# Optimization experiments

Hardware: AMD Instinct MI355X
Metric: run time of the kernel (lower is better)

The kernel has to match this reference:

```python
"""Two-layer hybrid bidirectional encoder trunk with parallel head groups.

Each layer applies three sandwich-normalised residual sub-layers:
  1. Parallel token mixing. One combined input projection of the RMS-normalised
     stream is split column-wise into three head groups: a multi-scale centred
     pooling mixer (PoolFormer style), a chunked spatial-gating unit (gMLP
     style) and a 2-D Fourier mixer (FNet style). Group outputs are
     concatenated and sent through one output projection.
  2. Cross-attention (4 heads) from every token into 256 memory tokens.
  3. Dense SwiGLU channel mixer.
Every sub-layer is RMSNorm -> f -> RMSNorm, and the post-norm output is added
to the residual stream.

Inputs:  x   (BATCH, SEQ, D_MODEL) float32
         mem (BATCH, MEM_LEN, D_MODEL) float32
         per-layer parameters stacked along a leading DEPTH axis.
Output:  (BATCH, SEQ, D_MODEL)
"""
import jax, jax.numpy as jnp
from jax import lax

D_MODEL = 1024
BATCH = 4
SEQ = 8192
DEPTH = 2

MIX_WIDTH = D_MODEL
POOL_WINDOWS = (2, 4, 8, 16)
POOL_GROUPS = len(POOL_WINDOWS)
POOL_WIDTH = D_MODEL // 4
POOL_GROUP_DIM = POOL_WIDTH // POOL_GROUPS
SGU_CHUNK = 128
SGU_HEADS = 4
SGU_WIDTH = D_MODEL // 2
SGU_HEAD_DIM = SGU_WIDTH // SGU_HEADS
FNET_HEADS = 4
FNET_WIDTH = D_MODEL // 4
FNET_HEAD_DIM = FNET_WIDTH // FNET_HEADS
IN_PROJ_WIDTH = POOL_WIDTH + 2 * SGU_WIDTH + FNET_WIDTH
MEM_LEN = 256
XA_HEADS = 4
XA_HEAD_DIM = D_MODEL // XA_HEADS
FFN_HIDDEN = -(-8 * D_MODEL // (3 * 256)) * 256
RMS_EPS = 1e-6
LN_EPS = 1e-5


def _rmsnorm(x, g):
    xf = x.astype(jnp.float32)
    y = xf * lax.rsqrt(jnp.mean(xf * xf, axis=-1, keepdims=True) + RMS_EPS)
    return (y * g.astype(jnp.float32)).astype(x.dtype)


def _layernorm(x, g):
    xf = x.astype(jnp.float32)
    mu = jnp.mean(xf, axis=-1, keepdims=True)
    xc = xf - mu
    y = xc * lax.rsqrt(jnp.mean(xc * xc, axis=-1, keepdims=True) + LN_EPS)
    return (y * g.astype(jnp.float32)).astype(x.dtype)


def _pool_mixer(xa, w, scale):
    """Centred multi-scale average pooling minus identity.
    xa (B,S,POOL_WIDTH); w (G,Cg,Cg); scale (POOL_WIDTH,)."""
    b, s, _ = xa.shape
    xf = xa.astype(jnp.float32)
    csum = jnp.concatenate(
        [jnp.zeros((b, 1, POOL_WIDTH), jnp.float32), lax.cumsum(xf, axis=1)], axis=1)
    t = jnp.arange(s)
    pooled = []
    for g, win in enumerate(POOL_WINDOWS):
        left = win // 2
        right = win - 1 - left
        lo = jnp.clip(t - left, 0, s - 1)
        hi = jnp.clip(t + right, 0, s - 1)
        cg = csum[..., g * POOL_GROUP_DIM:(g + 1) * POOL_GROUP_DIM]
        window_sum = jnp.take(cg, hi + 1, axis=1) - jnp.take(cg, lo, axis=1)
        count = (hi - lo + 1).astype(jnp.float32)[None, :, None]
        pooled.append(window_sum / count)
    pooled = jnp.stack(pooled, axis=2)
    diff = (pooled - xf.reshape(b, s, POOL_GROUPS, POOL_GROUP_DIM)).astype(xa.dtype)
    y = jnp.einsum('bsgc,gcd->bsgd', diff, w).reshape(b, s, POOL_WIDTH)
    return y * scale


def _spatial_gating(u, v, v_gain, w_s, b_s):
    """u * (W_s v + b) with per-head 128x128 position mixing inside chunks of 128.
    u, v (B,S,SGU_WIDTH); w_s (H,P,P); b_s (H,P)."""
    b, s, _ = u.shape
    v = _layernorm(v, v_gain)
    vc = v.reshape(b, s // SGU_CHUNK, SGU_CHUNK, SGU_HEADS, SGU_HEAD_DIM)
    mixed = jnp.einsum('hpq,bnqhc->bnphc', w_s, vc) + jnp.transpose(b_s)[None, None, :, :, None]
    return u * mixed.reshape(b, s, SGU_WIDTH)


def _fourier_mixer(xc, w):
    """Real part of the orthonormal 2-D DFT over (positions, head channels), then a
    per-head linear map. xc (B,S,FNET_WIDTH); w (H,C,C)."""
    b, s, _ = xc.shape
    xh = xc.astype(jnp.float32).reshape(b, s, FNET_HEADS, FNET_HEAD_DIM)
    f = jnp.fft.fftn(xh, axes=(1, 3), norm='ortho').real.astype(xc.dtype)
    return jnp.einsum('bshc,hcd->bshd', f, w).reshape(b, s, FNET_WIDTH)


def _memory_attention(h, m, wq, wk, wv, wo):
    """Bidirectional multi-head cross-attention from tokens h (B,S,D) into memory m (B,M,D)."""
    b, s, _ = h.shape
    q = (h @ wq).reshape(b, s, XA_HEADS, XA_HEAD_DIM)
    k = (m @ wk).reshape(b, MEM_LEN, XA_HEADS, XA_HEAD_DIM)
    v = (m @ wv).reshape(b, MEM_LEN, XA_HEADS, XA_HEAD_DIM)
    scores = jnp.einsum('bshd,bmhd->bhsm', q, k).astype(jnp.float32) * (XA_HEAD_DIM ** -0.5)
    p = jax.nn.softmax(scores, axis=-1).astype(h.dtype)
    o = jnp.einsum('bhsm,bmhd->bshd', p, v).reshape(b, s, D_MODEL)
    return o @ wo


def _swiglu(h, wg, wu, wd):
    return (jax.nn.silu(h @ wg) * (h @ wu)) @ wd


def setup_inputs(seed: int = 0) -> dict:
    key = jax.random.key(seed)
    ks = jax.random.split(key, 32)
    L, D = DEPTH, D_MODEL

    def nrm(k, shape, fan_in):
        return jax.random.normal(k, shape, jnp.float32) * (fan_in ** -0.5)

    def gain(k, shape):
        return 1.0 + 0.05 * jax.random.normal(k, shape, jnp.float32)

    return {
        "x": jax.random.normal(ks[0], (BATCH, SEQ, D), jnp.float32),
        "mem": jax.random.normal(ks[1], (BATCH, MEM_LEN, D), jnp.float32),
        "ln_mix_pre": gain(ks[2], (L, D)),
        "w_in": nrm(ks[3], (L, D, IN_PROJ_WIDTH), D),
        "pool_w": nrm(ks[4], (L, POOL_GROUPS, POOL_GROUP_DIM, POOL_GROUP_DIM), POOL_GROUP_DIM),
        "pool_scale": gain(ks[5], (L, POOL_WIDTH)),
        "sgu_norm": gain(ks[6], (L, SGU_WIDTH)),
        "sgu_w": nrm(ks[7], (L, SGU_HEADS, SGU_CHUNK, SGU_CHUNK), SGU_CHUNK),
        "sgu_b": gain(ks[8], (L, SGU_HEADS, SGU_CHUNK)),
        "fnet_w": nrm(ks[9], (L, FNET_HEADS, FNET_HEAD_DIM, FNET_HEAD_DIM), FNET_HEAD_DIM),
        "w_out": nrm(ks[10], (L, MIX_WIDTH, D), MIX_WIDTH),
        "ln_mix_post": gain(ks[11], (L, D)),
        "ln_xa_pre": gain(ks[12], (L, D)),
        "ln_mem": gain(ks[13], (L, D)),
        "xa_wq": nrm(ks[14], (L, D, D), D),
        "xa_wk": nrm(ks[15], (L, D, D), D),
        "xa_wv": nrm(ks[16], (L, D, D), D),
        "xa_wo": nrm(ks[17], (L, D, D), D),
        "ln_xa_post": gain(ks[18], (L, D)),
        "ln_ffn_pre": gain(ks[19], (L, D)),
        "ffn_wg": nrm(ks[20], (L, D, FFN_HIDDEN), D),
        "ffn_wu": nrm(ks[21], (L, D, FFN_HIDDEN), D),
        "ffn_wd": nrm(ks[22], (L, FFN_HIDDEN, D), FFN_HIDDEN),
        "ln_ffn_post": gain(ks[23], (L, D)),
    }


def reference(x, mem, ln_mix_pre, w_in, pool_w, pool_scale, sgu_norm, sgu_w, sgu_b,
              fnet_w, w_out, ln_mix_post, ln_xa_pre, ln_mem, xa_wq, xa_wk, xa_wv,
              xa_wo, ln_xa_post, ln_ffn_pre, ffn_wg, ffn_wu, ffn_wd, ln_ffn_post):
    s_a = POOL_WIDTH
    s_u = s_a + SGU_WIDTH
    s_v = s_u + SGU_WIDTH
    for l in range(DEPTH):
        h = _rmsnorm(x, ln_mix_pre[l])
        z = h @ w_in[l]
        za = z[..., :s_a]
        zu = z[..., s_a:s_u]
        zv = z[..., s_u:s_v]
        zc = z[..., s_v:]
        ya = _pool_mixer(za, pool_w[l], pool_scale[l])
        yb = _spatial_gating(zu, zv, sgu_norm[l], sgu_w[l], sgu_b[l])
        yc = _fourier_mixer(zc, fnet_w[l])
        y = jnp.concatenate([ya, yb, yc], axis=-1) @ w_out[l]
        x = x + _rmsnorm(y, ln_mix_post[l])
        m = _rmsnorm(mem, ln_mem[l])
        h = _rmsnorm(x, ln_xa_pre[l])
        y = _memory_attention(h, m, xa_wq[l], xa_wk[l], xa_wv[l], xa_wo[l])
        x = x + _rmsnorm(y, ln_xa_post[l])
        h = _rmsnorm(x, ln_ffn_pre[l])
        y = _swiglu(h, ffn_wg[l], ffn_wu[l], ffn_wd[l])
        x = x + _rmsnorm(y, ln_ffn_post[l])
    return x
```

## Files before the change

kernel.hip:

```cpp
#include <hip/hip_runtime.h>
#include <hip/hip_cooperative_groups.h>
#include <cstdio>
#include <cstdint>
namespace cg = cooperative_groups;

#ifndef MK_PER_PHASE
#define MK_PER_PHASE 0
#endif

#ifndef DBG_MASK
#define DBG_MASK 0xFFFFFFFFu
#endif
#define DBG(b) ((DBG_MASK >> (b)) & 1u)
#define LAS __attribute__((address_space(3)))
typedef unsigned short bf16_t;
typedef short bf16x8 __attribute__((ext_vector_type(8)));
typedef float f32x4 __attribute__((ext_vector_type(4)));
typedef float f32x2 __attribute__((ext_vector_type(2)));
typedef unsigned u32x4 __attribute__((ext_vector_type(4)));
typedef unsigned u32x2 __attribute__((ext_vector_type(2)));

constexpr int NB = 4, SEQ = 8192, DM = 1024, MT = NB * SEQ, NL = 2;
constexpr int NZ = 1792;
constexpr int FF = 2816, FF2 = 5632;
constexpr int MROWS = 1024;
constexpr float RMS_EPS = 1e-6f, LN_EPS = 1e-5f;

constexpr size_t MiB = 1u << 20;
constexpr size_t WS_F1 = 0, WS_F2 = 64 * 1024, WS_TWC = 192 * 1024, WS_TWS = 224 * 1024, WS_RSMEM = 256 * 1024;
constexpr size_t WS_RS = 1 * MiB, WS_MEMB = 2 * MiB, WS_KB = 4 * MiB, WS_VT = 8 * MiB;
constexpr size_t WS_W = 16 * MiB, W_LAYER = 32 * MiB;
constexpr size_t W_IN = 0, W_OUT = 4 * MiB, W_Q = 6 * MiB, W_K = 8 * MiB, W_V = 10 * MiB, W_O = 12 * MiB, W_GU = 14 * MiB, W_D = 25 * MiB, W_SGU = 31 * MiB;
constexpr size_t WS_XB = 80 * MiB, WS_Y = 144 * MiB, WS_R = 208 * MiB;
constexpr size_t R_Z = 0, R_CAT = 112 * MiB, R_A1 = 176 * MiB, R_A2 = 208 * MiB;
constexpr size_t R_Q = 0, R_P = 64 * MiB;
constexpr size_t R_ACT = 0;
constexpr size_t WS_END = 448 * MiB;

constexpr int LDS_BYTES = 147456;
constexpr int XCH_OFF = 131072;

__device__ __forceinline__ unsigned f2bf(float f) { unsigned u = __builtin_bit_cast(unsigned, f); return (u + 0x7fffu + ((u >> 16) & 1u)) >> 16; }
__device__ __forceinline__ unsigned pk2(float lo, float hi) { return f2bf(lo) | (f2bf(hi) << 16); }
__device__ __forceinline__ float bflo(unsigned w) { return __builtin_bit_cast(float, w << 16); }
__device__ __forceinline__ float bfhi(unsigned w) { return __builtin_bit_cast(float, w & 0xffff0000u); }
__device__ __forceinline__ unsigned cvt_pk_bf16(float lo, float hi) { unsigned r; asm volatile("v_cvt_pk_bf16_f32 %0, %1, %2" : "=v"(r) : "v"(lo), "v"(hi)); return r; }
__device__ __forceinline__ float wave_sum(float v) {
#pragma unroll
    for (int o = 1; o < 64; o <<= 1) v += __shfl_xor(v, o);
    return v;
}
#define LDS_WAIT() asm volatile("s_waitcnt lgkmcnt(0)" ::: "memory")

namespace pg8 {
#define PG8_LAS __attribute__((address_space(3)))
constexpr int BM = 256, BK = 64, HALF = 128, HTB = HALF * BK * 2  , STAGE_BYTES = 8 * HTB, NXCD = 8, WGM = 8;

__host__ __device__ __forceinline__ int lds_byte(int r, int c) { const int st = (r >> 4) * 2 + (c >> 5), rr = r & 15, cc = c & 31, ob = rr * 64 + cc * 2; return st * 1024 + (ob ^ (((ob >> 9) & 1) << 5)); }
__host__ __device__ __forceinline__ void stage_rc(int b, int& R, int& C) { const int st = b / 1024, sb = b % 1024, swz = sb ^ (((sb >> 9) & 1) << 5); R = (st >> 1) * 16 + swz / 64; C = (st & 1) * 32 + (swz % 64) / 2; }
__host__ __device__ __forceinline__ int perm32(int rho) { const int n = rho >> 4, i = rho & 15; return 8 * (i >> 2) + 4 * n + (i & 3); }

struct Unit { int pm, pn; };
struct Gemm { const bf16_t* A; const bf16_t* Bt; int lda, ldb, K, nM, nN, b_div; long a_pm, a_pn, b_pn, b_pq; };
__device__ __forceinline__ Gemm mk_gemm(const bf16_t* A, int lda, const bf16_t* Bt, int ldb, int K, int nM, int nN) {
    Gemm g; g.A = A; g.Bt = Bt; g.lda = lda; g.ldb = ldb; g.K = K; g.nM = nM; g.nN = nN; g.b_div = 1;
    g.a_pm = 512L * lda; g.a_pn = 0; g.b_pn = 512L * ldb; g.b_pq = 0; return g;
}

struct StaticOrder {
    int nM, nN, nwg, G, c;
    __host__ __device__ void init(int nM_, int nN_, int G_, int c_) { nM = nM_; nN = nN_; nwg = nM * nN; G = G_; c = c_; }
    __host__ __device__ bool next(int i, Unit& u) const {
        const long L = (long)i * G + c; if (L >= nwg) return false;
        int wgid = (int)L; { const int q = nwg / NXCD, r = nwg % NXCD, xcd = wgid % NXCD, off = wgid / NXCD; wgid = (xcd < r ? xcd * (q + 1) : r * (q + 1) + (xcd - r) * q) + off; }
        const int nig = WGM * nN, gid = wgid / nig, fm = gid * WGM, gsz = (nM - fm) < WGM ? (nM - fm) : WGM;
        u.pm = fm + ((wgid % nig) % gsz); u.pn = (wgid % nig) / gsz; return true;
    }
};

typedef f32x4 Acc[2][2][4][2];

__device__ __forceinline__ u32x4 pack8(f32x4 v0, f32x4 v1) { u32x4 w; w.x = cvt_pk_bf16(v0[0], v0[1]); w.y = cvt_pk_bf16(v0[2], v0[3]); w.z = cvt_pk_bf16(v1[0], v1[1]); w.w = cvt_pk_bf16(v1[2], v1[3]); return w; }

struct EpiRow {
    static constexpr bool PERM = true;
    bf16_t* O; int ldc; const float* rs;
    __device__ __forceinline__ void operator()(Acc& acc, const Unit& u, int wr, int wc, int fr, int fq, int ui) const {
        asm volatile("" : "+v"(fr), "+v"(fq));
        const int row0 = u.pm * BM + wr * 64 + fr, col0 = u.pn * BM + wc * 32 + 8 * fq;
#pragma unroll
        for (int ai = 0; ai < 2; ++ai)
#pragma unroll
            for (int m = 0; m < 4; ++m) { const int row = row0 + ai * HALF + m * 16; const float s = rs ? rs[row] : 1.f; bf16_t* rowp = O + (size_t)row * ldc + col0;
#pragma unroll
                for (int bj = 0; bj < 2; ++bj) *(u32x4*)(rowp + bj * HALF) = pack8(acc[ai][bj][m][0] * s, acc[ai][bj][m][1] * s); }
    }
};
// ... 20 lines not shown
    static constexpr bool PERM = true;
    bf16_t* O; int ldc; const float* rs;
    __device__ __forceinline__ void operator()(Acc& acc, const Unit& u, int wr, int wc, int fr, int fq, int ui) const {
        asm volatile("" : "+v"(fr), "+v"(fq));
        const int row0 = u.pm * BM + wr * 64 + fr, col0 = u.pn * HALF + wc * 32 + 8 * fq;
#pragma unroll
        for (int ai = 0; ai < 2; ++ai)
#pragma unroll
            for (int m = 0; m < 4; ++m) { const int row = row0 + ai * HALF + m * 16; const float s = rs[row];
                f32x4 o[2];
#pragma unroll
                for (int n = 0; n < 2; ++n) { const f32x4 g = acc[ai][0][m][n] * s, up = acc[ai][1][m][n] * s;
#pragma unroll
                    for (int i = 0; i < 4; ++i) o[n][i] = g[i] * __builtin_amdgcn_rcpf(1.f + __expf(-g[i])) * up[i]; }
                *(u32x4*)(O + (size_t)row * ldc + col0) = pack8(o[0], o[1]); }
    }
};
struct EpiSoftmax {
    static constexpr bool PERM = true;
    bf16_t* P; int ldc; PG8_LAS unsigned char* xl;
    __device__ __forceinline__ void operator()(Acc& acc, const Unit& u, int wr, int wc, int fr, int fq, int ui) const {
        asm volatile("" : "+v"(fr), "+v"(fq));
        PG8_LAS f32x2* X = (PG8_LAS f32x2*)(xl + (ui & 1) * 8192);
        float lm[2][4];
#pragma unroll
        for (int ai = 0; ai < 2; ++ai)
#pragma unroll
            for (int m = 0; m < 4; ++m) {
                float mx = -3.0e38f;
#pragma unroll
                for (int bj = 0; bj < 2; ++bj)
#pragma unroll
                    for (int n = 0; n < 2; ++n) { const f32x4 v = acc[ai][bj][m][n]; mx = fmaxf(mx, fmaxf(fmaxf(v[0], v[1]), fmaxf(v[2], v[3]))); }
                mx = fmaxf(mx, __shfl_xor(mx, 16)); mx = fmaxf(mx, __shfl_xor(mx, 32));
                float s = 0.f;
#pragma unroll
                for (int bj = 0; bj < 2; ++bj)
#pragma unroll
                    for (int n = 0; n < 2; ++n) { f32x4 v = acc[ai][bj][m][n];
#pragma unroll
                        for (int i = 0; i < 4; ++i) { v[i] = __expf(v[i] - mx); s += v[i]; }
                        acc[ai][bj][m][n] = v; }
                s += __shfl_xor(s, 16); s += __shfl_xor(s, 32);
                if (fq == 0) X[(ai * HALF + wr * 64 + m * 16 + fr) * 4 + wc] = (f32x2){mx, s};
                lm[ai][m] = mx;
            }
        asm volatile("s_waitcnt lgkmcnt(0)" ::: "memory"); __builtin_amdgcn_s_barrier(); asm volatile("" ::: "memory");
#pragma unroll
        for (int ai = 0; ai < 2; ++ai)
#pragma unroll
            for (int m = 0; m < 4; ++m) { const int r = ai * HALF + wr * 64 + m * 16 + fr;
                const f32x2 e0 = X[r * 4 + 0], e1 = X[r * 4 + 1], e2 = X[r * 4 + 2], e3 = X[r * 4 + 3];
                const float gm = fmaxf(fmaxf(e0.x, e1.x), fmaxf(e2.x, e3.x));
                const float tot = e0.y * __expf(e0.x - gm) + e1.y * __expf(e1.x - gm) + e2.y * __expf(e2.x - gm) + e3.y * __expf(e3.x - gm);
                const float f = __expf(lm[ai][m] - gm) / tot;
                bf16_t* rowp = P + (size_t)(u.pm * BM + r) * ldc + u.pn * BM + wc * 32 + 8 * fq;
#pragma unroll
                for (int bj = 0; bj < 2; ++bj) *(u32x4*)(rowp + bj * HALF) = pack8(acc[ai][bj][m][0] * f, acc[ai][bj][m][1] * f); }
    }
};
struct EpiFFT1 {
    static constexpr bool PERM = true;
    bf16_t* A2; const float* twc_; const float* tws_;
    __device__ __forceinline__ void operator()(Acc& acc, const Unit& u, int wr, int wc, int fr, int fq, int ui) const {
        asm volatile("" : "+v"(fr), "+v"(fq));
        if (wr != 0) return;
        const float* twc = twc_; const float* tws = tws_;
        asm volatile("" : "+s"(twc), "+s"(tws));
        const int s20 = wc * 32 + 8 * fq;
#pragma unroll
        for (int m = 0; m < 4; ++m) { const int k1 = 16 * m + fr;
#pragma unroll
            for (int n = 0; n < 2; ++n) { const f32x4 c4 = *(const f32x4*)(twc + k1 * 128 + s20 + 4 * n), s4 = *(const f32x4*)(tws + k1 * 128 + s20 + 4 * n);
#pragma unroll
                for (int bj = 0; bj < 2; ++bj) { const f32x4 tr = acc[0][bj][m][n], ti = acc[1][bj][m][n]; acc[0][bj][m][n] = tr * c4 + ti * s4; acc[1][bj][m][n] = ti * c4 - tr * s4; } }
#pragma unroll
            for (int bj = 0; bj < 2; ++bj) { const int bc = u.pn * 2 + bj, b = bc >> 8, c = bc & 255;
                bf16_t* dst = A2 + ((size_t)((b * 64 + k1) * 256 + c)) * 256 + s20;
                *(u32x4*)dst = pack8(acc[0][bj][m][0], acc[0][bj][m][1]);
                *(u32x4*)(dst + 128) = pack8(acc[1][bj][m][0], acc[1][bj][m][1]); } }
    }
};
struct EpiFFT2 {
    static constexpr bool PERM = true;
    bf16_t* cat;
    __device__ __forceinline__ void operator()(Acc& acc, const Unit& u, int wr, int wc, int fr, int fq, int ui) const {
        asm volatile("" : "+v"(fr), "+v"(fq));
        const int b = u.pn >> 6, k1 = u.pn & 63;
#pragma unroll
        for (int m = 0; m < 4; ++m) { const int k2 = 64 * wr + 16 * m + fr; const size_t token = (size_t)b * SEQ + k1 + 64 * k2;
            bf16_t* rowp = cat + token * DM + 768 + wc * 32 + 8 * fq;
#pragma unroll
            for (int bj = 0; bj < 2; ++bj) *(u32x4*)(rowp + bj * HALF) = pack8(acc[0][bj][m][0], acc[0][bj][m][1]); }
    }
};

template <class Epi>
__device__ __forceinline__ void gemm_phase(PG8_LAS unsigned char* lds, const Gemm g, const StaticOrder& S, const Epi& E) {
    int tid = threadIdx.x; asm volatile("" : "+v"(tid));
    const int wid = __builtin_amdgcn_readfirstlane(tid >> 6), lane = tid & 63, wr = wid >> 2, wc = wid & 3, fr = lane & 15, fq = lane >> 4;
    const int K = g.K, nt = K / BK;
    unsigned voffA[2], voffB[2];
#pragma unroll
    for (int i = 0; i < 2; ++i) { int R, C; stage_rc(tid * 16 + i * 8192, R, C); const int Rb = Epi::PERM ? ((R & ~31) + perm32(R & 31)) : R;
        voffA[i] = (unsigned)(R * g.lda + C) * 2u; voffB[i] = (unsigned)(Rb * g.ldb + C) * 2u; }
    const size_t kstep = (size_t)(BK * 2);
    const size_t hstepA = (size_t)HALF * g.lda * 2, hstepB = (size_t)HALF * g.ldb * 2;
    const unsigned ldsw = (unsigned)wid * 1024u;
    const int aoff = lds_byte(wr * 64 + fr, fq * 8), boff = lds_byte(wc * 32 + fr, fq * 8);
#define PG8_ABASE(u) ((const char*)g.A + (size_t)(u).pm * g.a_pm + (size_t)(u).pn * g.a_pn)
#define PG8_BBASE(u) ((const char*)g.Bt + (size_t)(u).pn * g.b_pn + (size_t)((u).pm / g.b_div) * g.b_pq)
#define PG8_SA(b, h) (((b) * 2 + (h)) * HTB)
#define PG8_SB(b, h) ((4 + (b) * 2 + (h)) * HTB)
#define PG8_STAGE(bufoff, gbase, voff) do { _Pragma("unroll") for (int _i = 0; _i < 2; ++_i) \
        __builtin_amdgcn_global_load_lds((const unsigned*)((const char*)(gbase) + (voff)[_i]), (PG8_LAS unsigned*)(lds + (bufoff) + ldsw + _i * 8192), 16, 0, 0); } while (0)
#define PG8_LDA(dst, b, h) do { _Pragma("unroll") for (int m = 0; m < 4; ++m) _Pragma("unroll") for (int k = 0; k < 2; ++k) dst[m][k] = *(const PG8_LAS bf16x8*)(lds + PG8_SA(b, h) + aoff + m * 2048 + k * 1024); } while (0)
#define PG8_LDB(dst, b, h) do { _Pragma("unroll") for (int n = 0; n < 2; ++n) _Pragma("unroll") for (int k = 0; k < 2; ++k) dst[n][k] = *(const PG8_LAS bf16x8*)(lds + PG8_SB(b, h) + boff + n * 2048 + k * 1024); } while (0)
#define PG8_MMA(ai, bj, At, Bt) do { __builtin_amdgcn_s_setprio(1); _Pragma("unroll") for (int m = 0; m < 4; ++m) _Pragma("unroll") for (int n = 0; n < 2; ++n) _Pragma("unroll") for (int k = 0; k < 2; ++k) \
        acc[ai][bj][m][n] = __builtin_amdgcn_mfma_f32_16x16x32_bf16(Bt[n][k], At[m][k], acc[ai][bj][m][n], 0, 0, 0); __builtin_amdgcn_s_setprio(0); } while (0)
#define PG8_WAIT_V(n) asm volatile("s_waitcnt vmcnt(" #n ")" ::: "memory")
#define PG8_WAIT_L(n) asm volatile("s_waitcnt lgkmcnt(" #n ")" ::: "memory")
#define PG8_BAR __builtin_amdgcn_s_barrier()
#define PG8_SCHED __builtin_amdgcn_sched_barrier(0)
    Unit cur, nxt; int ui = 0;
// ... 208 lines not shown
            const u32x2 uu = *(const u32x2*)(z + (size_t)token * NZ + 256 + ch);
            u32x2 w; w.x = pk2(bflo(uu.x) * (a[0] + bs), bfhi(uu.x) * (a[1] + bs)); w.y = pk2(bflo(uu.y) * (a[2] + bs), bfhi(uu.y) * (a[3] + bs));
            *(u32x2*)(cat + (size_t)token * DM + 256 + ch) = w; }
    }
}
__device__ __forceinline__ void t1_job(LAS unsigned char* lds, const bf16_t* z, bf16_t* A1, int job, int tid, int wid, int lane) {
    const int b = job >> 7, s2 = job & 127;
    LAS unsigned* tile = (LAS unsigned*)lds;
    __syncthreads();
#pragma unroll
    for (int i = 0; i < 8; ++i) { const int s1 = wid * 8 + i;
        const u32x4 v = *(const u32x4*)(z + (size_t)(b * SEQ + 128 * s1 + s2) * NZ + 1280 + lane * 8);
        LAS unsigned* d = tile + s1 * 257 + lane * 4; d[0] = v.x; d[1] = v.y; d[2] = v.z; d[3] = v.w; }
    __syncthreads();
    const LAS unsigned short* t16 = (const LAS unsigned short*)lds;
#pragma unroll
    for (int it = 0; it < 8; ++it) { const int idx = it * 512 + tid, s1b = idx & 7, ri = (idx >> 3) & 1, c = idx >> 4;
        const LAS unsigned short* s = t16 + (s1b * 8) * 514 + ri * 256 + c;
        u32x4 w; w.x = (unsigned)s[0 * 514] | ((unsigned)s[1 * 514] << 16); w.y = (unsigned)s[2 * 514] | ((unsigned)s[3 * 514] << 16);
        w.z = (unsigned)s[4 * 514] | ((unsigned)s[5 * 514] << 16); w.w = (unsigned)s[6 * 514] | ((unsigned)s[7 * 514] << 16);
        *(u32x4*)(A1 + ((size_t)((b * 256 + c) * 128 + s2)) * 128 + ri * 64 + s1b * 8) = w; }
}

struct Args { const float* in[24]; float* out; unsigned char* ws; int ph_lo, ph_hi; };
constexpr int PH_PER_LAYER = 14, N_PHASES = 1 + NL * PH_PER_LAYER;

__global__ void __launch_bounds__(512, 2) enc_fwd(Args args) {
    extern __shared__ __attribute__((aligned(16))) unsigned char lds_raw[];
    LAS unsigned char* lds = (LAS unsigned char*)lds_raw;
    cg::grid_group grid = cg::this_grid();
    const int G = gridDim.x, bid = blockIdx.x, NGW = G * 8, NT = G * 512;
#define TID_BEGIN int tid = threadIdx.x; asm volatile("" : "+v"(tid)); const int lane = tid & 63, wid = __builtin_amdgcn_readfirstlane(tid >> 6), gw = bid * 8 + wid, gtid = bid * 512 + tid; (void)gw; (void)gtid; (void)lane
    unsigned char* ws = args.ws;
    const int lo = args.ph_lo, hi = args.ph_hi;
#define IN(k) (lo <= (k) && (k) < hi)
#define SEAM(k) do { if (IN(k) && IN((k) + 1)) grid.sync(); } while (0)

#define PH_BEGIN(lv) unsigned char* W = ws; int L = (lv); asm volatile("" : "+s"(W), "+s"(L))
#define PB(off) ((bf16_t*)(W + (off)))
#define PF(off) ((float*)(W + (off)))
#define WLP(off) ((bf16_t*)(W + WS_W + (size_t)L * W_LAYER + (off)))
    if (IN(0) && DBG(0)) {
        PH_BEGIN(0); TID_BEGIN;
        bf16_t* F1 = PB(WS_F1); bf16_t* F2 = PB(WS_F2); float* twc = PF(WS_TWC); float* tws = PF(WS_TWS); float* rsmem = PF(WS_RSMEM); float* rs = PF(WS_RS);
        bf16_t* memb = PB(WS_MEMB); bf16_t* xb = PB(WS_XB);
        LAS float* scr = (LAS float*)(lds + wid * 16384);
        constexpr int I_FF = 512, I_OF = 1024, I_TR = 7168, I_SG = 128, I_LAYER = I_FF + I_OF + I_TR + I_SG;
        constexpr int I_F1 = 64, I_F2 = 128, I_TW = 16, I_GLOB = I_F1 + I_F2 + I_TW;
        constexpr int NITEMS = NL * I_LAYER + I_GLOB;
        for (int it = gw; it < NITEMS; it += NGW) {
            int r = it;
            if (r >= NL * I_LAYER) {
                r -= NL * I_LAYER;
                if (r < I_F1) {
#pragma unroll 1
                    for (int e = 0; e < 8; ++e) { const int idx = r * 512 + e * 64 + lane, row = idx >> 7, col = idx & 127, ro = row >> 7, k1 = row & 127, ri = col >> 6, s1 = col & 63;
                        float sn, cs; sincospif((float)((k1 * s1) & 63) * (1.0f / 32.0f), &sn, &cs);
                        float v = (ro == ri) ? cs : (ro == 0 ? sn : -sn); if (k1 >= 64) v = 0.f;
                        F1[idx] = (bf16_t)f2bf(v * 0.125f); }
                } else if (r < I_F1 + I_F2) {
                    r -= I_F1;
#pragma unroll 1
                    for (int e = 0; e < 8; ++e) { const int idx = r * 512 + e * 64 + lane, row = idx >> 8, col = idx & 255, ri = col >> 7, s2 = col & 127;
                        float sn, cs; sincospif((float)((row * s2) & 127) * (1.0f / 64.0f), &sn, &cs);
                        float v = ri ? sn : cs; if (row >= 128) v = 0.f;
// ... 15 lines not shown
                if (r < 512) outfold_item(args.in[4] + (size_t)l * 4 * 64 * 64, args.in[5] + l * 256, w_out, 0, Wout_t, r, lane);
                else outfold_item(args.in[9] + (size_t)l * 4 * 64 * 64, nullptr, w_out, 768, Wout_t, r - 512, lane);
                continue; } r -= I_OF;
            if (r < I_TR) {
                if (r < 640) { transpose_item(w_in, 1536, 64 * (r / 40), 32 * (r % 40), Win_t, 1024, 32 * (r % 40), args.in[2] + l * 1024, 1.f, scr, lane); continue; } r -= 640;
                if (r < 256) { transpose_item(w_out, 1024, 256 + 64 * (r / 32), 32 * (r % 32), Wout_t, 1024, 32 * (r % 32), nullptr, 1.f, scr, lane); continue; } r -= 256;
                if (r < 2048) { const int which = r >> 9, rr = r & 511;
                    const float* W = args.in[14 + which] + (size_t)l * 1024 * 1024;
                    const float* gn = which == 0 ? args.in[12] + l * 1024 : (which == 3 ? nullptr : args.in[13] + l * 1024);
                    transpose_item(W, 1024, 64 * (rr / 32), 32 * (rr % 32), (bf16_t*)(wl + W_Q + (size_t)which * 2 * MiB), 1024, 32 * (rr % 32), gn, which == 0 ? 0.0625f : 1.f, scr, lane); continue; } r -= 2048;
                if (r < 2816) { const int which = r / 1408, rr = r % 1408, n0 = 32 * (rr % 88);
                    transpose_item(args.in[20 + which] + (size_t)l * 1024 * FF, FF, 64 * (rr / 88), n0, (bf16_t*)(wl + W_GU), 1024, (n0 >> 7) * 256 + which * 128 + (n0 & 127), args.in[19] + l * 1024, 1.f, scr, lane); continue; } r -= 2816;
                transpose_item(args.in[22] + (size_t)l * FF * 1024, 1024, 64 * (r / 32), 32 * (r % 32), (bf16_t*)(wl + W_D), FF, 32 * (r % 32), nullptr, 1.f, scr, lane);
                continue; } r -= I_TR;
            {
                const float* src = args.in[7] + (size_t)l * 65536 + r * 512 + lane * 8; bf16_t* dst = (bf16_t*)(wl + W_SGU) + r * 512 + lane * 8;
                const f32x4 a = *(const f32x4*)src, b = *(const f32x4*)(src + 4);
                u32x4 w; w.x = pk2(a[0], a[1]); w.y = pk2(a[2], a[3]); w.z = pk2(b[0], b[1]); w.w = pk2(b[2], b[3]); *(u32x4*)dst = w;
            }
        }
        for (int m = gw; m < MROWS; m += NGW) row_to_bf16_rs(args.in[1] + (size_t)m * DM, memb + (size_t)m * DM, rsmem + m, lane);
        for (int m = gw; m < MT; m += NGW) row_to_bf16_rs(args.in[0] + (size_t)m * DM, xb + (size_t)m * DM, rs + m, lane);
    }
    SEAM(0);

#pragma unroll 1
    for (int l = 0; l < NL; ++l) {
        const int p0 = 1 + l * PH_PER_LAYER;
        if (IN(p0 + 0)) {
            if (DBG(1)) { PH_BEGIN(l); pg8::Gemm g = pg8::mk_gemm(PB(WS_XB), DM, WLP(W_IN), DM, DM, MT / 256, NZ / 256); pg8::StaticOrder S; S.init(g.nM, g.nN, G, bid);
              pg8::EpiRow E{PB(WS_R + R_Z), NZ, PF(WS_RS)}; pg8::gemm_phase(lds, g, S, E); }
            if (l == 0 && DBG(2)) {
#pragma unroll 1
                for (int l2 = 0; l2 < NL; ++l2) {
                    { PH_BEGIN(l2); pg8::Gemm g = pg8::mk_gemm(PB(WS_MEMB), DM, WLP(W_K), DM, DM, 4, 4); pg8::StaticOrder S; S.init(4, 4, G, (bid + G - (128 + 32 * l2) % G) % G);
                      pg8::EpiRow E{PB(WS_KB) + (size_t)L * MROWS * DM, DM, PF(WS_RSMEM)}; pg8::gemm_phase(lds, g, S, E); }
                    { PH_BEGIN(l2); pg8::Gemm g = pg8::mk_gemm(WLP(W_V), DM, PB(WS_MEMB), DM, DM, 4, 4); pg8::StaticOrder S; S.init(4, 4, G, (bid + G - (144 + 32 * l2) % G) % G);
                      pg8::EpiCol E{PB(WS_VT) + (size_t)L * MROWS * DM, DM, PF(WS_RSMEM)}; pg8::gemm_phase(lds, g, S, E); }
                }
            }
        }
        SEAM(p0 + 0);
        if (IN(p0 + 1) && DBG(3)) {
            PH_BEGIN(l); TID_BEGIN;
            const bf16_t* zb = PB(WS_R + R_Z); bf16_t* cat = PB(WS_R + R_CAT);
            for (int j = bid; j < 512; j += G) t1_job(lds, zb, PB(WS_R + R_A1), j, tid, wid, lane);
            for (int j = bid; j < 256; j += G) sgu_chunk(lds, zb, cat, WLP(W_SGU), args.in[6] + L * 512, args.in[8] + L * 512, j, tid, wid, lane);
            pool_items(zb, cat, gtid, NT);
            __syncthreads();
        }
        SEAM(p0 + 1);
        if (IN(p0 + 2) && DBG(4)) {
            PH_BEGIN(l);
            pg8::Gemm g = pg8::mk_gemm(PB(WS_F1), 128, PB(WS_R + R_A1), 128, 128, 1, 512); pg8::StaticOrder S; S.init(1, 512, G, bid);
            pg8::EpiFFT1 E{PB(WS_R + R_A2), PF(WS_TWC), PF(WS_TWS)}; pg8::gemm_phase(lds, g, S, E);
        }
        SEAM(p0 + 2);
        if (IN(p0 + 3) && DBG(5)) {
            PH_BEGIN(l);
            pg8::Gemm g = pg8::mk_gemm(PB(WS_F2), 256, PB(WS_R + R_A2), 256, 256, 1, 256); pg8::StaticOrder S; S.init(1, 256, G, bid);
            pg8::EpiFFT2 E{PB(WS_R + R_CAT)}; pg8::gemm_phase(lds, g, S, E);
        }
        SEAM(p0 + 3);
        if (IN(p0 + 4) && DBG(6)) {
            PH_BEGIN(l);
            pg8::Gemm g = pg8::mk_gemm(PB(WS_R + R_CAT), DM, WLP(W_OUT), DM, DM, MT / 256, 4); pg8::StaticOrder S; S.init(g.nM, g.nN, G, bid);
            pg8::EpiRow E{PB(WS_Y), DM, nullptr}; pg8::gemm_phase(lds, g, S, E);
        }
        SEAM(p0 + 4);
        if (IN(p0 + 5) && DBG(7)) { PH_BEGIN(l); TID_BEGIN; residual_rows(L == 0 ? args.in[0] : args.out, args.out, PB(WS_Y), args.in[11] + L * 1024, PB(WS_XB), PF(WS_RS), true, gw, NGW, lane); }
        SEAM(p0 + 5);
        if (IN(p0 + 6) && DBG(8)) {
            PH_BEGIN(l);
            pg8::Gemm g = pg8::mk_gemm(PB(WS_XB), DM, WLP(W_Q), DM, DM, MT / 256, 4); pg8::StaticOrder S; S.init(g.nM, g.nN, G, bid);
            pg8::EpiRow E{PB(WS_R + R_Q), DM, PF(WS_RS)}; pg8::gemm_phase(lds, g, S, E);
        }
        SEAM(p0 + 6);
        if (IN(p0 + 7) && DBG(9)) {
            PH_BEGIN(l);
            pg8::Gemm g = pg8::mk_gemm(PB(WS_R + R_Q), DM, PB(WS_KB) + (size_t)L * MROWS * DM, DM, 256, MT / 256, 4); g.a_pn = 512; g.b_pn = 512; g.b_pq = 512L * DM; g.b_div = 32;
            pg8::StaticOrder S; S.init(g.nM, g.nN, G, bid);
            pg8::EpiSoftmax E{PB(WS_R + R_P), DM, lds + XCH_OFF}; pg8::gemm_phase(lds, g, S, E);
        }
        SEAM(p0 + 7);
        if (IN(p0 + 8) && DBG(10)) {
            PH_BEGIN(l);
            pg8::Gemm g = pg8::mk_gemm(PB(WS_R + R_P), DM, PB(WS_VT) + (size_t)L * MROWS * DM, DM, 256, MT / 256, 4); g.a_pn = 512; g.b_pn = 512L * DM; g.b_pq = 512; g.b_div = 32;
            pg8::StaticOrder S; S.init(g.nM, g.nN, G, bid);
            pg8::EpiRow E{PB(WS_R + R_Q), DM, nullptr}; pg8::gemm_phase(lds, g, S, E);
        }
        SEAM(p0 + 8);
        if (IN(p0 + 9) && DBG(11)) {
            PH_BEGIN(l);
            pg8::Gemm g = pg8::mk_gemm(PB(WS_R + R_Q), DM, WLP(W_O), DM, DM, MT / 256, 4); pg8::StaticOrder S; S.init(g.nM, g.nN, G, bid);
            pg8::EpiRow E{PB(WS_Y), DM, nullptr}; pg8::gemm_phase(lds, g, S, E);
        }
        SEAM(p0 + 9);
        if (IN(p0 + 10) && DBG(7)) { PH_BEGIN(l); TID_BEGIN; residual_rows(args.out, args.out, PB(WS_Y), args.in[18] + L * 1024, PB(WS_XB), PF(WS_RS), true, gw, NGW, lane); }
        SEAM(p0 + 10);
        if (IN(p0 + 11) && DBG(12)) {
            PH_BEGIN(l);
            pg8::Gemm g = pg8::mk_gemm(PB(WS_XB), DM, WLP(W_GU), DM, DM, MT / 256, FF2 / 256); pg8::StaticOrder S; S.init(g.nM, g.nN, G, bid);
            pg8::EpiSwiGLU E{PB(WS_R + R_ACT), FF, PF(WS_RS)}; pg8::gemm_phase(lds, g, S, E);
        }
        SEAM(p0 + 11);
        if (IN(p0 + 12) && DBG(13)) {
            PH_BEGIN(l);
            pg8::Gemm g = pg8::mk_gemm(PB(WS_R + R_ACT), FF, WLP(W_D), FF, FF, MT / 256, 4); pg8::StaticOrder S; S.init(g.nM, g.nN, G, bid);
            pg8::EpiRow E{PB(WS_Y), DM, nullptr}; pg8::gemm_phase(lds, g, S, E);
        }
        SEAM(p0 + 12);
        if (IN(p0 + 13) && DBG(7)) { PH_BEGIN(l); TID_BEGIN; residual_rows(args.out, args.out, PB(WS_Y), args.in[23] + L * 1024, PB(WS_XB), PF(WS_RS), L + 1 < NL, gw, NGW, lane); }
        SEAM(p0 + 13);
    }
#undef IN
#undef SEAM
}

extern "C" void kernel_launch(void* const* d_in, const int* in_sizes, int n_in, void* d_out, int out_size, void* d_ws, size_t ws_size, hipStream_t stream) {
    static int grid = 0;
    if (grid == 0) {
        if (n_in != 24 || in_sizes[0] != MT * DM || out_size != MT * DM || ws_size < WS_END) { fprintf(stderr, "kernel_launch: unexpected shapes (n_in %d, ws %zu)\n", n_in, ws_size); grid = -1; return; }
        int dev = 0, cus = 0, per_cu = 0;
        if (hipGetDevice(&dev) != hipSuccess || hipDeviceGetAttribute(&cus, hipDeviceAttributeMultiprocessorCount, dev) != hipSuccess) { grid = -1; return; }
        if (hipFuncSetAttribute((const void*)enc_fwd, hipFuncAttributeMaxDynamicSharedMemorySize, LDS_BYTES) != hipSuccess) { fprintf(stderr, "kernel_launch: hipFuncSetAttribute failed\n"); grid = -1; return; }
        if (hipOccupancyMaxActiveBlocksPerMultiprocessor(&per_cu, (const void*)enc_fwd, 512, LDS_BYTES) != hipSuccess || per_cu < 1) { fprintf(stderr, "kernel_launch: occupancy query gives %d\n", per_cu); (void)hipGetLastError(); grid = -1; return; }
        grid = cus * per_cu;
    }
    if (grid < 0) return;
    Args a{};
    for (int i = 0; i < 24; ++i) a.in[i] = (const float*)d_in[i];
    a.out = (float*)d_out; a.ws = (unsigned char*)d_ws;
#if MK_PER_PHASE
    for (int p = 0; p < N_PHASES; ++p) { a.ph_lo = p; a.ph_hi = p + 1; hipLaunchKernelGGL(enc_fwd, dim3(grid), dim3(512), LDS_BYTES, stream, a); }
#else
    a.ph_lo = 0; a.ph_hi = N_PHASES;
    void* kargs[] = {&a};
    hipError_t e = hipLaunchCooperativeKernel((const void*)enc_fwd, dim3(grid), dim3(512), kargs, LDS_BYTES, stream);
    if (e != hipSuccess) fprintf(stderr, "kernel_launch: cooperative launch failed: %s (grid %d)\n", hipGetErrorString(e), grid);
// ... 3 lines not shown
```

Before: 3.378 ms.

## Replace grid.sync with hierarchical per-XCD atomic barrier between phases

Swaps cooperative grid.sync at phase seams for a two-level barrier. Blocks first arrive on a per-XCD counter, then one representative per XCD arrives on a top-level counter, which is meant to cut cross-die atomic traffic and barrier latency. It also adds REP_MASK-controlled phase repetition for timing experiments, off by default, plus minor softmax epilogue register cleanups. The custom barrier adds risks: a spin timeout fallback, a first-seam grid.sync used to discover how many blocks sit on each XCD, and zeroing of the barrier words at kernel entry by block 0.

New measurement: 2.740 ms. 1.23x faster.

```diff
diff --git a/kernel.hip b/kernel.hip
--- a/kernel.hip
+++ b/kernel.hip
@@ -12,6 +12,11 @@
 #define DBG_MASK 0xFFFFFFFFu
 #endif
 #define DBG(b) ((DBG_MASK >> (b)) & 1u)
+#ifndef REP_MASK
+#define REP_MASK 0u
+#endif
+#define REPS(b) (int)(((REP_MASK >> (b)) & 1u) + 1u)
+#define REPEAT(b) _Pragma("unroll 1") for (int rep_ = 0; rep_ < REPS(b); ++rep_)
 #define LAS __attribute__((address_space(3)))
 typedef unsigned short bf16_t;
 typedef short bf16x8 __attribute__((ext_vector_type(8)));
@@ -37,8 +42,9 @@
 constexpr size_t R_ACT = 0;
 constexpr size_t WS_END = 448 * MiB;
 
-constexpr int LDS_BYTES = 147456;
-constexpr int XCH_OFF = 131072;
+constexpr int XCH_OFF = 131072, MISC_OFF = XCH_OFF + 16384;
+constexpr int LDS_BYTES = MISC_OFF + 256;
+constexpr size_t WS_BAR = 320 * 1024;
 
 __device__ __forceinline__ unsigned f2bf(float f) { unsigned u = __builtin_bit_cast(unsigned, f); return (u + 0x7fffu + ((u >> 16) & 1u)) >> 16; }
 __device__ __forceinline__ unsigned pk2(float lo, float hi) { return f2bf(lo) | (f2bf(hi) << 16); }
@@ -68,11 +74,11 @@
 }
 
 struct StaticOrder {
-    int nM, nN, nwg, G, c;
-    __host__ __device__ void init(int nM_, int nN_, int G_, int c_) { nM = nM_; nN = nN_; nwg = nM * nN; G = G_; c = c_; }
+    int nM, nN, nwg, G, c, nrep;
+    __host__ __device__ void init(int nM_, int nN_, int G_, int c_, int nrep_ = 1) { nM = nM_; nN = nN_; nwg = nM * nN; G = G_; c = c_; nrep = nrep_; }
     __host__ __device__ bool next(int i, Unit& u) const {
-        const long L = (long)i * G + c; if (L >= nwg) return false;
-        int wgid = (int)L; { const int q = nwg / NXCD, r = nwg % NXCD, xcd = wgid % NXCD, off = wgid / NXCD; wgid = (xcd < r ? xcd * (q + 1) : r * (q + 1) + (xcd - r) * q) + off; }
+        const long L = (long)i * G + c; if (L >= (long)nwg * nrep) return false;
+        int wgid = (int)L; if (nrep > 1 && wgid >= nwg) wgid -= nwg; { const int q = nwg / NXCD, r = nwg % NXCD, xcd = wgid % NXCD, off = wgid / NXCD; wgid = (xcd < r ? xcd * (q + 1) : r * (q + 1) + (xcd - r) * q) + off; }
         const int nig = WGM * nN, gid = wgid / nig, fm = gid * WGM, gsz = (nM - fm) < WGM ? (nM - fm) : WGM;
         u.pm = fm + ((wgid % nig) % gsz); u.pn = (wgid % nig) / gsz; return true;
     }
@@ -139,7 +145,6 @@
     __device__ __forceinline__ void operator()(Acc& acc, const Unit& u, int wr, int wc, int fr, int fq, int ui) const {
         asm volatile("" : "+v"(fr), "+v"(fq));
         PG8_LAS f32x2* X = (PG8_LAS f32x2*)(xl + (ui & 1) * 8192);
-        float lm[2][4];
 #pragma unroll
         for (int ai = 0; ai < 2; ++ai)
 #pragma unroll
@@ -160,7 +165,6 @@
                         acc[ai][bj][m][n] = v; }
                 s += __shfl_xor(s, 16); s += __shfl_xor(s, 32);
                 if (fq == 0) X[(ai * HALF + wr * 64 + m * 16 + fr) * 4 + wc] = (f32x2){mx, s};
-                lm[ai][m] = mx;
             }
         asm volatile("s_waitcnt lgkmcnt(0)" ::: "memory"); __builtin_amdgcn_s_barrier(); asm volatile("" ::: "memory");
 #pragma unroll
@@ -170,7 +174,8 @@
                 const f32x2 e0 = X[r * 4 + 0], e1 = X[r * 4 + 1], e2 = X[r * 4 + 2], e3 = X[r * 4 + 3];
                 const float gm = fmaxf(fmaxf(e0.x, e1.x), fmaxf(e2.x, e3.x));
                 const float tot = e0.y * __expf(e0.x - gm) + e1.y * __expf(e1.x - gm) + e2.y * __expf(e2.x - gm) + e3.y * __expf(e3.x - gm);
-                const float f = __expf(lm[ai][m] - gm) / tot;
+                const float own = wc == 0 ? e0.x : (wc == 1 ? e1.x : (wc == 2 ? e2.x : e3.x));
+                const float f = __expf(own - gm) / tot;
                 bf16_t* rowp = P + (size_t)(u.pm * BM + r) * ldc + u.pn * BM + wc * 32 + 8 * fq;
 #pragma unroll
                 for (int bj = 0; bj < 2; ++bj) *(u32x4*)(rowp + bj * HALF) = pack8(acc[ai][bj][m][0] * f, acc[ai][bj][m][1] * f); }
@@ -195,7 +200,8 @@
             for (int bj = 0; bj < 2; ++bj) { const int bc = u.pn * 2 + bj, b = bc >> 8, c = bc & 255;
                 bf16_t* dst = A2 + ((size_t)((b * 64 + k1) * 256 + c)) * 256 + s20;
                 *(u32x4*)dst = pack8(acc[0][bj][m][0], acc[0][bj][m][1]);
-                *(u32x4*)(dst + 128) = pack8(acc[1][bj][m][0], acc[1][bj][m][1]); } }
+                *(u32x4*)(dst + 128) = pack8(acc[1][bj][m][0], acc[1][bj][m][1]); }
+            asm volatile("" ::: "memory"); }
     }
 };
 struct EpiFFT2 {
@@ -216,7 +222,7 @@
 __device__ __forceinline__ void gemm_phase(PG8_LAS unsigned char* lds, const Gemm g, const StaticOrder& S, const Epi& E) {
     int tid = threadIdx.x; asm volatile("" : "+v"(tid));
     const int wid = __builtin_amdgcn_readfirstlane(tid >> 6), lane = tid & 63, wr = wid >> 2, wc = wid & 3, fr = lane & 15, fq = lane >> 4;
-    const int K = g.K, nt = K / BK;
+    int nt = g.K / BK; asm volatile("" : "+s"(nt));
     unsigned voffA[2], voffB[2];
 #pragma unroll
     for (int i = 0; i < 2; ++i) { int R, C; stage_rc(tid * 16 + i * 8192, R, C); const int Rb = Epi::PERM ? ((R & ~31) + perm32(R & 31)) : R;
@@ -471,6 +477,67 @@
         *(u32x4*)(A1 + ((size_t)((b * 256 + c) * 128 + s2)) * 128 + ri * 64 + s1b * 8) = w; }
 }
 
+#define XB_TMO      128
+#define XB_XCNT(j)  (256  + 64 * (j))
+#define XB_XSUB(j)  (1280 + 64 * (j))
+#define XB_XGEN(j)  (2304 + 64 * (j))
+#define XB_TOP      3328
+#define XB_TOPGEN   3392
+#define XCD_BAR_WORDS 3456
+#define XB_SPIN_CAP (1u << 18)
+__device__ __forceinline__ unsigned xb_ld(unsigned* p)              { return __hip_atomic_load(p, __ATOMIC_RELAXED, __HIP_MEMORY_SCOPE_AGENT); }
+__device__ __forceinline__ unsigned xb_add(unsigned* p, unsigned v) { return __hip_atomic_fetch_add(p, v, __ATOMIC_RELAXED, __HIP_MEMORY_SCOPE_AGENT); }
+__device__ __forceinline__ unsigned xb_xcc_id() { return (unsigned)__builtin_amdgcn_s_getreg((3 << 11) | 20) & 0xFu; }
+#define XB_SPIN(cond, bar) do { unsigned _sp = 0; while (cond) { __builtin_amdgcn_s_sleep(1); \
+    if ((++_sp & 255u) == 0u) { if (xb_ld(&(bar)[XB_TMO])) break; if (_sp > XB_SPIN_CAP) { atomicAdd(&(bar)[XB_TMO], 1u); break; } } } } while (0)
+struct XcdBarrier { unsigned* bar; unsigned x; volatile LAS unsigned* st; };
+__device__ __forceinline__ XcdBarrier xcd_barrier_post(unsigned* bar, volatile LAS unsigned* st) {
+    XcdBarrier b; b.bar = bar; b.x = xb_xcc_id(); b.st = st;
+    if (threadIdx.x == 0) (void)xb_add(&bar[XB_XCNT(b.x)], 1u);
+    return b;
+}
+__device__ __forceinline__ void xcd_barrier_complete(unsigned* bar, unsigned x, unsigned& nloc, unsigned& nx) {
+    const unsigned G = gridDim.x * gridDim.y * gridDim.z;
+    unsigned sum, cnt, mine, sp = 0u;
+    for (;;) {
+        sum = 0u; cnt = 0u; mine = 0u;
+#pragma unroll
+        for (unsigned j = 0; j < 16; ++j) { const unsigned c = xb_ld(&bar[XB_XCNT(j)]); sum += c; cnt += (c > 0u) ? 1u : 0u; mine = (j == x) ? c : mine; }
+        if (sum == G) break;
+        __builtin_amdgcn_s_sleep(1);
+        if ((++sp & 255u) == 0u) { if (xb_ld(&bar[XB_TMO])) break; if (sp > XB_SPIN_CAP) { atomicAdd(&bar[XB_TMO], 1u); break; } }
+    }
+    nloc = mine > 0u ? mine : 1u; nx = cnt > 0u ? cnt : 1u;
+}
+__device__ __forceinline__ void xcd_barrier(const XcdBarrier& b) {
+    asm volatile("s_waitcnt vmcnt(0)" ::: "memory");
+    __syncthreads();
+    if (threadIdx.x == 0) {
+        unsigned* bar = b.bar;
+        __builtin_amdgcn_s_waitcnt(0);
+        unsigned nloc = b.st[0], nx = b.st[1];
+        if (nloc == 0u) { xcd_barrier_complete(bar, b.x, nloc, nx); b.st[0] = nloc; b.st[1] = nx; }
+        const unsigned old = xb_add(&bar[XB_XSUB(b.x)], 1u);
+        const unsigned gen = old / nloc;
+        if (old + 1u == (gen + 1u) * nloc) {
+            __builtin_amdgcn_fence(__ATOMIC_RELEASE, "agent");
+            asm volatile("s_waitcnt vmcnt(0)" ::: "memory");
+            const unsigned og = xb_add(&bar[XB_TOP], 1u);
+            const unsigned tg = og / nx;
+            if (og + 1u == (tg + 1u) * nx) xb_add(&bar[XB_TOPGEN], 1u);
+            else XB_SPIN(xb_ld(&bar[XB_TOPGEN]) == tg, bar);
+            __builtin_amdgcn_fence(__ATOMIC_ACQUIRE, "agent");
+            xb_add(&bar[XB_XGEN(b.x)], 1u);
+            asm volatile("s_waitcnt vmcnt(0)" ::: "memory");
+        } else {
+            XB_SPIN(xb_ld(&bar[XB_XGEN(b.x)]) == gen, bar);
+            __builtin_amdgcn_fence(__ATOMIC_ACQUIRE, "agent");
+            asm volatile("s_waitcnt vmcnt(0)" ::: "memory");
+        }
+    }
+    __syncthreads();
+}
+
 struct Args { const float* in[24]; float* out; unsigned char* ws; int ph_lo, ph_hi; };
 constexpr int PH_PER_LAYER = 14, N_PHASES = 1 + NL * PH_PER_LAYER;
 
@@ -483,13 +550,18 @@
     unsigned char* ws = args.ws;
     const int lo = args.ph_lo, hi = args.ph_hi;
 #define IN(k) (lo <= (k) && (k) < hi)
-#define SEAM(k) do { if (IN(k) && IN((k) + 1)) grid.sync(); } while (0)
+    if (threadIdx.x < 64) ((LAS unsigned*)(lds + MISC_OFF))[threadIdx.x] = 0u;
+    if (bid == 0) for (int i = threadIdx.x; i < 4096; i += 512) ((unsigned*)(ws + WS_BAR))[i] = 0u;
+    __syncthreads();
+    XcdBarrier xbar; xbar.bar = (unsigned*)(ws + WS_BAR); xbar.x = 0; xbar.st = (volatile LAS unsigned*)(lds + MISC_OFF + 32);
+#define SEAM0() do { if (IN(0) && IN(1)) { grid.sync(); xbar = xcd_barrier_post((unsigned*)(ws + WS_BAR), (volatile LAS unsigned*)(lds + MISC_OFF + 32)); } } while (0)
+#define SEAM(k) do { if (IN(k) && IN((k) + 1)) xcd_barrier(xbar); } while (0)
 
 #define PH_BEGIN(lv) unsigned char* W = ws; int L = (lv); asm volatile("" : "+s"(W), "+s"(L))
 #define PB(off) ((bf16_t*)(W + (off)))
 #define PF(off) ((float*)(W + (off)))
 #define WLP(off) ((bf16_t*)(W + WS_W + (size_t)L * W_LAYER + (off)))
-    if (IN(0) && DBG(0)) {
+    if (IN(0) && DBG(0)) REPEAT(0) {
         PH_BEGIN(0); TID_BEGIN;
         bf16_t* F1 = PB(WS_F1); bf16_t* F2 = PB(WS_F2); float* twc = PF(WS_TWC); float* tws = PF(WS_TWS); float* rsmem = PF(WS_RSMEM); float* rs = PF(WS_RS);
         bf16_t* memb = PB(WS_MEMB); bf16_t* xb = PB(WS_XB);
@@ -551,26 +623,26 @@
         for (int m = gw; m < MROWS; m += NGW) row_to_bf16_rs(args.in[1] + (size_t)m * DM, memb + (size_t)m * DM, rsmem + m, lane);
         for (int m = gw; m < MT; m += NGW) row_to_bf16_rs(args.in[0] + (size_t)m * DM, xb + (size_t)m * DM, rs + m, lane);
     }
-    SEAM(0);
+    SEAM0();
 
 #pragma unroll 1
     for (int l = 0; l < NL; ++l) {
         const int p0 = 1 + l * PH_PER_LAYER;
         if (IN(p0 + 0)) {
-            if (DBG(1)) { PH_BEGIN(l); pg8::Gemm g = pg8::mk_gemm(PB(WS_XB), DM, WLP(W_IN), DM, DM, MT / 256, NZ / 256); pg8::StaticOrder S; S.init(g.nM, g.nN, G, bid);
+            if (DBG(1)) { PH_BEGIN(l); pg8::Gemm g = pg8::mk_gemm(PB(WS_XB), DM, WLP(W_IN), DM, DM, MT / 256, NZ / 256); pg8::StaticOrder S; S.init(g.nM, g.nN, G, bid, REPS(1));
               pg8::EpiRow E{PB(WS_R + R_Z), NZ, PF(WS_RS)}; pg8::gemm_phase(lds, g, S, E); }
             if (l == 0 && DBG(2)) {
 #pragma unroll 1
                 for (int l2 = 0; l2 < NL; ++l2) {
-                    { PH_BEGIN(l2); pg8::Gemm g = pg8::mk_gemm(PB(WS_MEMB), DM, WLP(W_K), DM, DM, 4, 4); pg8::StaticOrder S; S.init(4, 4, G, (bid + G - (128 + 32 * l2) % G) % G);
+                    { PH_BEGIN(l2); pg8::Gemm g = pg8::mk_gemm(PB(WS_MEMB), DM, WLP(W_K), DM, DM, 4, 4); pg8::StaticOrder S; S.init(4, 4, G, (bid + G - (128 + 32 * l2) % G) % G, REPS(2));
                       pg8::EpiRow E{PB(WS_KB) + (size_t)L * MROWS * DM, DM, PF(WS_RSMEM)}; pg8::gemm_phase(lds, g, S, E); }
-                    { PH_BEGIN(l2); pg8::Gemm g = pg8::mk_gemm(WLP(W_V), DM, PB(WS_MEMB), DM, DM, 4, 4); pg8::StaticOrder S; S.init(4, 4, G, (bid + G - (144 + 32 * l2) % G) % G);
+                    { PH_BEGIN(l2); pg8::Gemm g = pg8::mk_gemm(WLP(W_V), DM, PB(WS_MEMB), DM, DM, 4, 4); pg8::StaticOrder S; S.init(4, 4, G, (bid + G - (144 + 32 * l2) % G) % G, REPS(2));
                       pg8::EpiCol E{PB(WS_VT) + (size_t)L * MROWS * DM, DM, PF(WS_RSMEM)}; pg8::gemm_phase(lds, g, S, E); }
                 }
             }
         }
         SEAM(p0 + 0);
-        if (IN(p0 + 1) && DBG(3)) {
+        if (IN(p0 + 1) && DBG(3)) REPEAT(3) {
             PH_BEGIN(l); TID_BEGIN;
             const bf16_t* zb = PB(WS_R + R_Z); bf16_t* cat = PB(WS_R + R_CAT);
             for (int j = bid; j < 512; j += G) t1_job(lds, zb, PB(WS_R + R_A1), j, tid, wid, lane);
@@ -581,69 +653,73 @@
         SEAM(p0 + 1);
         if (IN(p0 + 2) && DBG(4)) {
             PH_BEGIN(l);
-            pg8::Gemm g = pg8::mk_gemm(PB(WS_F1), 128, PB(WS_R + R_A1), 128, 128, 1, 512); pg8::StaticOrder S; S.init(1, 512, G, bid);
+            pg8::Gemm g = pg8::mk_gemm(PB(WS_F1), 128, PB(WS_R + R_A1), 128, 128, 1, 512); pg8::StaticOrder S; S.init(1, 512, G, bid, REPS(4));
             pg8::EpiFFT1 E{PB(WS_R + R_A2), PF(WS_TWC), PF(WS_TWS)}; pg8::gemm_phase(lds, g, S, E);
         }
         SEAM(p0 + 2);
         if (IN(p0 + 3) && DBG(5)) {
             PH_BEGIN(l);
-            pg8::Gemm g = pg8::mk_gemm(PB(WS_F2), 256, PB(WS_R + R_A2), 256, 256, 1, 256); pg8::StaticOrder S; S.init(1, 256, G, bid);
+            pg8::Gemm g = pg8::mk_gemm(PB(WS_F2), 256, PB(WS_R + R_A2), 256, 256, 1, 256); pg8::StaticOrder S; S.init(1, 256, G, bid, REPS(5));
             pg8::EpiFFT2 E{PB(WS_R + R_CAT)}; pg8::gemm_phase(lds, g, S, E);
         }
         SEAM(p0 + 3);
         if (IN(p0 + 4) && DBG(6)) {
             PH_BEGIN(l);
-            pg8::Gemm g = pg8::mk_gemm(PB(WS_R + R_CAT), DM, WLP(W_OUT), DM, DM, MT / 256, 4); pg8::StaticOrder S; S.init(g.nM, g.nN, G, bid);
+            pg8::Gemm g = pg8::mk_gemm(PB(WS_R + R_CAT), DM, WLP(W_OUT), DM, DM, MT / 256, 4); pg8::StaticOrder S; S.init(g.nM, g.nN, G, bid, REPS(6));
             pg8::EpiRow E{PB(WS_Y), DM, nullptr}; pg8::gemm_phase(lds, g, S, E);
         }
         SEAM(p0 + 4);
+        if (IN(p0 + 5) && DBG(7)) { if (REPS(7) > 1) { PH_BEGIN(l); TID_BEGIN; residual_rows(args.in[0], (float*)(W + WS_R), PB(WS_Y), args.in[11] + L * 1024, PB(WS_R + 128 * MiB), PF(WS_R + 200 * MiB), true, gw, NGW, lane); } }
         if (IN(p0 + 5) && DBG(7)) { PH_BEGIN(l); TID_BEGIN; residual_rows(L == 0 ? args.in[0] : args.out, args.out, PB(WS_Y), args.in[11] + L * 1024, PB(WS_XB), PF(WS_RS), true, gw, NGW, lane); }
         SEAM(p0 + 5);
         if (IN(p0 + 6) && DBG(8)) {
             PH_BEGIN(l);
-            pg8::Gemm g = pg8::mk_gemm(PB(WS_XB), DM, WLP(W_Q), DM, DM, MT / 256, 4); pg8::StaticOrder S; S.init(g.nM, g.nN, G, bid);
+            pg8::Gemm g = pg8::mk_gemm(PB(WS_XB), DM, WLP(W_Q), DM, DM, MT / 256, 4); pg8::StaticOrder S; S.init(g.nM, g.nN, G, bid, REPS(8));
             pg8::EpiRow E{PB(WS_R + R_Q), DM, PF(WS_RS)}; pg8::gemm_phase(lds, g, S, E);
         }
         SEAM(p0 + 6);
         if (IN(p0 + 7) && DBG(9)) {
             PH_BEGIN(l);
             pg8::Gemm g = pg8::mk_gemm(PB(WS_R + R_Q), DM, PB(WS_KB) + (size_t)L * MROWS * DM, DM, 256, MT / 256, 4); g.a_pn = 512; g.b_pn = 512; g.b_pq = 512L * DM; g.b_div = 32;
-            pg8::StaticOrder S; S.init(g.nM, g.nN, G, bid);
+            pg8::StaticOrder S; S.init(g.nM, g.nN, G, bid, REPS(9));
             pg8::EpiSoftmax E{PB(WS_R + R_P), DM, lds + XCH_OFF}; pg8::gemm_phase(lds, g, S, E);
         }
         SEAM(p0 + 7);
         if (IN(p0 + 8) && DBG(10)) {
             PH_BEGIN(l);
             pg8::Gemm g = pg8::mk_gemm(PB(WS_R + R_P), DM, PB(WS_VT) + (size_t)L * MROWS * DM, DM, 256, MT / 256, 4); g.a_pn = 512; g.b_pn = 512L * DM; g.b_pq = 512; g.b_div = 32;
-            pg8::StaticOrder S; S.init(g.nM, g.nN, G, bid);
+            pg8::StaticOrder S; S.init(g.nM, g.nN, G, bid, REPS(10));
             pg8::EpiRow E{PB(WS_R + R_Q), DM, nullptr}; pg8::gemm_phase(lds, g, S, E);
         }
         SEAM(p0 + 8);
         if (IN(p0 + 9) && DBG(11)) {
             PH_BEGIN(l);
-            pg8::Gemm g = pg8::mk_gemm(PB(WS_R + R_Q), DM, WLP(W_O), DM, DM, MT / 256, 4); pg8::StaticOrder S; S.init(g.nM, g.nN, G, bid);
+            pg8::Gemm g = pg8::mk_gemm(PB(WS_R + R_Q), DM, WLP(W_O), DM, DM, MT / 256, 4); pg8::StaticOrder S; S.init(g.nM, g.nN, G, bid, REPS(11));
             pg8::EpiRow E{PB(WS_Y), DM, nullptr}; pg8::gemm_phase(lds, g, S, E);
         }
         SEAM(p0 + 9);
+        if (IN(p0 + 10) && DBG(7)) { if (REPS(7) > 1) { PH_BEGIN(l); TID_BEGIN; residual_rows(args.in[0], (float*)(W + WS_R), PB(WS_Y), args.in[18] + L * 1024, PB(WS_R + 128 * MiB), PF(WS_R + 200 * MiB), true, gw, NGW, lane); } }
         if (IN(p0 + 10) && DBG(7)) { PH_BEGIN(l); TID_BEGIN; residual_rows(args.out, args.out, PB(WS_Y), args.in[18] + L * 1024, PB(WS_XB), PF(WS_RS), true, gw, NGW, lane); }
         SEAM(p0 + 10);
         if (IN(p0 + 11) && DBG(12)) {
             PH_BEGIN(l);
-            pg8::Gemm g = pg8::mk_gemm(PB(WS_XB), DM, WLP(W_GU), DM, DM, MT / 256, FF2 / 256); pg8::StaticOrder S; S.init(g.nM, g.nN, G, bid);
+            pg8::Gemm g = pg8::mk_gemm(PB(WS_XB), DM, WLP(W_GU), DM, DM, MT / 256, FF2 / 256); pg8::StaticOrder S; S.init(g.nM, g.nN, G, bid, REPS(12));
             pg8::EpiSwiGLU E{PB(WS_R + R_ACT), FF, PF(WS_RS)}; pg8::gemm_phase(lds, g, S, E);
         }
         SEAM(p0 + 11);
         if (IN(p0 + 12) && DBG(13)) {
             PH_BEGIN(l);
-            pg8::Gemm g = pg8::mk_gemm(PB(WS_R + R_ACT), FF, WLP(W_D), FF, FF, MT / 256, 4); pg8::StaticOrder S; S.init(g.nM, g.nN, G, bid);
+            pg8::Gemm g = pg8::mk_gemm(PB(WS_R + R_ACT), FF, WLP(W_D), FF, FF, MT / 256, 4); pg8::StaticOrder S; S.init(g.nM, g.nN, G, bid, REPS(13));
             pg8::EpiRow E{PB(WS_Y), DM, nullptr}; pg8::gemm_phase(lds, g, S, E);
         }
         SEAM(p0 + 12);
+        if (IN(p0 + 13) && DBG(7)) { if (REPS(7) > 1) { PH_BEGIN(l); TID_BEGIN; residual_rows(args.in[0], (float*)(W + WS_R), PB(WS_Y), args.in[23] + L * 1024, PB(WS_R + 128 * MiB), PF(WS_R + 200 * MiB), true, gw, NGW, lane); } }
         if (IN(p0 + 13) && DBG(7)) { PH_BEGIN(l); TID_BEGIN; residual_rows(args.out, args.out, PB(WS_Y), args.in[23] + L * 1024, PB(WS_XB), PF(WS_RS), L + 1 < NL, gw, NGW, lane); }
         SEAM(p0 + 13);
     }
 #undef IN
 #undef SEAM
+#undef SEAM0
 }
 
 extern "C" void kernel_launch(void* const* d_in, const int* in_sizes, int n_in, void* d_out, int out_size, void* d_ws, size_t ws_size, hipStream_t stream) {
```
